# Kernel optimization log

Measured on AMD Instinct MI355X. Metric: run time of the kernel, lower is better.

The kernel has to match this reference:

```python
"""Hybrid streaming-encoder residual block (Griffin-style parallel gated merge).

Inputs: x (BATCH, SEQ, D_MODEL) float32 plus per-layer parameters stacked on a
leading DEPTH axis. Output: (BATCH, SEQ, D_MODEL).

Per layer:
  xn = RMSNorm(x)
  [sb_q|sb_k|sb_v|df_q|df_k|df_v|gate_a|gate_b] = xn @ w_in   (one combined projection)
  A = stick-breaking attention (8 heads x 128, strictly causal per frame, no PE)
  B = differential attention (4 heads, q/k halves of 128, v of 256) with QK-norm,
      ALiBi distance penalty and block-causal chunk mask (CHUNK = 64)
  m = sigmoid(gate_a) * (A @ w_branch_a) + sigmoid(gate_b) * (B @ w_branch_b)
  h = x + m @ w_out
  out = h + SwiGLU(RMSNorm(h))
"""
import math
import jax
import jax.numpy as jnp
from jax import lax
import numpy as np

D_MODEL = 2048
BATCH = 4
SEQ = 4096
DEPTH = 1

CHUNK = 64
Q_BLOCK = 128
SB_HEADS = 8
SB_HEAD_DIM = 128
SB_WIDTH = SB_HEADS * SB_HEAD_DIM
DF_HEADS = 4
DF_HEAD_DIM = 128
DF_V_DIM = 2 * DF_HEAD_DIM
DF_QK_WIDTH = DF_HEADS * 2 * DF_HEAD_DIM
DF_V_WIDTH = DF_HEADS * DF_V_DIM
D_FF = int(math.ceil(8 * D_MODEL / 3 / 256) * 256)
IN_WIDTH = 3 * SB_WIDTH + 2 * DF_QK_WIDTH + DF_V_WIDTH + 2 * D_MODEL
EPS = 1e-6
SUBLN_EPS = 1e-5


def rms_norm(x, g, eps=EPS):
    xf = x.astype(jnp.float32)
    y = xf * lax.rsqrt(jnp.mean(xf * xf, axis=-1, keepdims=True) + eps)
    return (y * g.astype(jnp.float32)).astype(x.dtype)


def alibi_slopes(n_heads):
    return jnp.exp2(-8.0 * (jnp.arange(n_heads, dtype=jnp.float32) + 1.0) / n_heads)


def to_blocks(t):
    b, h, s, d = t.shape
    return t.reshape(b, h, s // Q_BLOCK, Q_BLOCK, d).transpose(2, 0, 1, 3, 4)


def from_blocks(t):
    nb, b, h, q, d = t.shape
    return t.transpose(1, 2, 0, 3, 4).reshape(b, h, nb * q, d)


def stick_breaking_attention(q, k, v):
    """q, k, v: (B, H, S, D). A[t,s] = beta_ts * prod_{s<j<t} (1 - beta_tj), s < t."""
    s_len, d = q.shape[2], q.shape[3]
    scale = 1.0 / math.sqrt(d)
    kpos = jnp.arange(s_len)

    def one_block(args):
        q_blk, i = args
        z = jnp.einsum('bhqd,bhkd->bhqk', q_blk, k).astype(jnp.float32) * scale
        qpos = i * Q_BLOCK + jnp.arange(Q_BLOCK)
        strict = kpos[None, :] < qpos[:, None]
        log_beta = jax.nn.log_sigmoid(z)
        log_one_minus = jnp.where(strict, jax.nn.log_sigmoid(-z), 0.0)
        tail = lax.cumsum(log_one_minus, axis=3, reverse=True) - log_one_minus
        w = jnp.where(strict, jnp.exp(log_beta + tail), 0.0)
        return jnp.einsum('bhqk,bhkd->bhqd', w.astype(v.dtype), v)

    nb = s_len // Q_BLOCK
    out = lax.map(one_block, (to_blocks(q), jnp.arange(nb)))
    return from_blocks(out)


def differential_attention(q1, q2, k1, k2, v, lam):
    """q*, k*: (B, H, S, DH) (already QK-normed); v: (B, H, S, 2DH); lam scalar.
    out = (softmax(q1 k1^T/sqrt(d) + bias) - lam * softmax(q2 k2^T/sqrt(d) + bias)) v
    bias = -m_h |t - s| on allowed (chunk-causal) keys, -inf elsewhere."""
    n_heads, s_len, d = q1.shape[1], q1.shape[2], q1.shape[3]
    scale = 1.0 / math.sqrt(d)
    slopes = alibi_slopes(n_heads)
    kpos = jnp.arange(s_len)

    def one_block(args):
        q1_blk, q2_blk, i = args
        qpos = i * Q_BLOCK + jnp.arange(Q_BLOCK)
        dist = jnp.abs(qpos[:, None] - kpos[None, :]).astype(jnp.float32)
        allowed = (kpos[None, :] // CHUNK) <= (qpos[:, None] // CHUNK)
        bias = jnp.where(allowed[None], -slopes[:, None, None] * dist[None], -jnp.inf)
        s1 = jnp.einsum('bhqd,bhkd->bhqk', q1_blk, k1).astype(jnp.float32) * scale + bias
        s2 = jnp.einsum('bhqd,bhkd->bhqk', q2_blk, k2).astype(jnp.float32) * scale + bias
        p = jax.nn.softmax(s1, axis=-1) - lam * jax.nn.softmax(s2, axis=-1)
        return jnp.einsum('bhqk,bhkd->bhqd', p.astype(v.dtype), v)

    nb = s_len // Q_BLOCK
    out = lax.map(one_block, (to_blocks(q1), to_blocks(q2), jnp.arange(nb)))
    return from_blocks(out)


def setup_inputs(seed: int = 0) -> dict:
    key = jax.random.key(seed)
    ks = jax.random.split(key, 18)
    f32 = jnp.float32

    def w(k, fan_in, fan_out):
        return jax.random.normal(k, (DEPTH, fan_in, fan_out), f32) * fan_in ** -0.5

    def gain(k, n):
        return 1.0 + 0.01 * jax.random.normal(k, (DEPTH, n), f32)

    return {
        "x": jax.random.normal(ks[0], (BATCH, SEQ, D_MODEL), f32),
        "norm1_g": gain(ks[1], D_MODEL),
        "w_in": w(ks[2], D_MODEL, IN_WIDTH),
        "q_norm_g": gain(ks[3], DF_HEAD_DIM),
        "k_norm_g": gain(ks[4], DF_HEAD_DIM),
        "lambda_q1": 0.1 * jax.random.normal(ks[5], (DEPTH, DF_HEAD_DIM), f32),
        "lambda_k1": 0.1 * jax.random.normal(ks[6], (DEPTH, DF_HEAD_DIM), f32),
        "lambda_q2": 0.1 * jax.random.normal(ks[7], (DEPTH, DF_HEAD_DIM), f32),
        "lambda_k2": 0.1 * jax.random.normal(ks[8], (DEPTH, DF_HEAD_DIM), f32),
        "subln_g": gain(ks[9], DF_V_DIM),
        "w_branch_a": w(ks[10], SB_WIDTH, D_MODEL),
        "w_branch_b": w(ks[11], DF_V_WIDTH, D_MODEL),
        "w_out": w(ks[12], D_MODEL, D_MODEL),
        "norm2_g": gain(ks[13], D_MODEL),
        "w_ffn_gate": w(ks[14], D_MODEL, D_FF),
        "w_ffn_up": w(ks[15], D_MODEL, D_FF),
        "w_ffn_down": w(ks[16], D_FF, D_MODEL),
    }


def reference(x, norm1_g, w_in, q_norm_g, k_norm_g, lambda_q1, lambda_k1, lambda_q2,
              lambda_k2, subln_g, w_branch_a, w_branch_b, w_out, norm2_g,
              w_ffn_gate, w_ffn_up, w_ffn_down):
    b, s, _ = x.shape
    split_points = np.cumsum([SB_WIDTH, SB_WIDTH, SB_WIDTH, DF_QK_WIDTH, DF_QK_WIDTH,
                              DF_V_WIDTH, D_MODEL]).tolist()
    for layer in range(DEPTH):
        lambda_init = 0.8 - 0.6 * math.exp(-0.3 * layer)

        xn = rms_norm(x, norm1_g[layer])
        proj = jnp.einsum('bsd,de->bse', xn, w_in[layer])
        sb_q, sb_k, sb_v, df_q, df_k, df_v, gate_a, gate_b = jnp.split(proj, split_points, axis=-1)

        heads_a = lambda t: t.reshape(b, s, SB_HEADS, SB_HEAD_DIM).transpose(0, 2, 1, 3)
        out_a = stick_breaking_attention(heads_a(sb_q), heads_a(sb_k), heads_a(sb_v))
        out_a = out_a.transpose(0, 2, 1, 3).reshape(b, s, SB_WIDTH)

        dq = df_q.reshape(b, s, DF_HEADS, 2, DF_HEAD_DIM).transpose(3, 0, 2, 1, 4)
        dk = df_k.reshape(b, s, DF_HEADS, 2, DF_HEAD_DIM).transpose(3, 0, 2, 1, 4)
        dq = rms_norm(dq, q_norm_g[layer])
        dk = rms_norm(dk, k_norm_g[layer])
        dv = df_v.reshape(b, s, DF_HEADS, DF_V_DIM).transpose(0, 2, 1, 3)
        lam = (jnp.exp(jnp.sum(lambda_q1[layer] * lambda_k1[layer]).astype(jnp.float32))
               - jnp.exp(jnp.sum(lambda_q2[layer] * lambda_k2[layer]).astype(jnp.float32))
               + lambda_init)
        out_b = differential_attention(dq[0], dq[1], dk[0], dk[1], dv, lam)
        out_b = rms_norm(out_b, subln_g[layer], SUBLN_EPS) * (1.0 - lambda_init)
        out_b = out_b.transpose(0, 2, 1, 3).reshape(b, s, DF_V_WIDTH)

        merged = (jax.nn.sigmoid(gate_a) * jnp.einsum('bse,ed->bsd', out_a, w_branch_a[layer])
                  + jax.nn.sigmoid(gate_b) * jnp.einsum('bse,ed->bsd', out_b, w_branch_b[layer]))
        x = x + jnp.einsum('bsd,de->bse', merged, w_out[layer])

        hn = rms_norm(x, norm2_g[layer])
        hidden = (jax.nn.silu(jnp.einsum('bsd,df->bsf', hn, w_ffn_gate[layer]))
                  * jnp.einsum('bsd,df->bsf', hn, w_ffn_up[layer]))
        x = x + jnp.einsum('bsf,fd->bsd', hidden, w_ffn_down[layer])
    return x
```

## Files before the change

### kernel.hip

```cpp
#include <hip/hip_runtime.h>
#include <hip/hip_cooperative_groups.h>
#include <cstdio>
namespace cg = cooperative_groups;

#ifndef FAST_GEMM
#define FAST_GEMM 0x1F2
#endif
#ifndef FAST_ATTN
#define FAST_ATTN 1
#endif
#ifndef REPEAT_MASK
#define REPEAT_MASK 0x000
#endif
#ifndef ONE_LAUNCH
#define ONE_LAUNCH 1
#endif

#define LAS __attribute__((address_space(3)))
typedef unsigned short bf16_t;
typedef short bf16x8 __attribute__((ext_vector_type(8)));
typedef float f32x4 __attribute__((ext_vector_type(4)));
typedef float f32x2 __attribute__((ext_vector_type(2)));
typedef unsigned u32x4 __attribute__((ext_vector_type(4)));
typedef unsigned u32x2 __attribute__((ext_vector_type(2)));
// ... 4 lines not shown
constexpr float QK_SCALE = 0.08838834764831845f;

constexpr size_t WS_WIN = 0;
constexpr size_t WS_WA = WS_WIN + (size_t)INW * DM * 2;
constexpr size_t WS_WB = WS_WA + (size_t)DM * 1024 * 2;
constexpr size_t WS_WOUT = WS_WB + (size_t)DM * 1024 * 2;
constexpr size_t WS_WGU = WS_WOUT + (size_t)DM * DM * 2;
constexpr size_t WS_WDN = WS_WGU + (size_t)2 * DFF * DM * 2;
constexpr size_t WS_XN = WS_WDN + (size_t)DM * DFF * 2;
constexpr size_t WS_QKV = WS_XN + (size_t)T * DM * 2;
constexpr size_t WS_GATES = WS_QKV + (size_t)T * QKVW * 2;
constexpr size_t WS_SSQ = WS_GATES + (size_t)T * GW * 2;
constexpr size_t WS_BAR = WS_SSQ + (size_t)T * 32 * 4;
constexpr size_t WS_BAR_BYTES = 16384;
constexpr size_t WS_END = WS_BAR + WS_BAR_BYTES;
constexpr size_t WS_TMP_OFF = WS_QKV + (size_t)T * DM * 2;

__device__ __forceinline__ float bf2f(bf16_t b) { return __uint_as_float(((unsigned)b) << 16); }
__device__ __forceinline__ bf16_t f2bf(float f) { unsigned u = __float_as_uint(f); u += 0x7FFFu + ((u >> 16) & 1u); return (bf16_t)(u >> 16); }
typedef __bf16 bf16x2_t __attribute__((ext_vector_type(2)));
__device__ __forceinline__ unsigned cvt_pk_bf16(float lo, float hi) { f32x2 v = {lo, hi}; bf16x2_t b = __builtin_convertvector(v, bf16x2_t); return __builtin_bit_cast(unsigned, b); }
__device__ __forceinline__ float fast_sigmoid(float v) { return __builtin_amdgcn_rcpf(1.0f + __builtin_amdgcn_exp2f(-1.4426950408889634f * v)); }

struct Args { const float* in[17]; float* out; unsigned char* ws; int ph_lo, ph_hi; };

__device__ __forceinline__ u32x4 pack8(const float* v) { u32x4 w; w.x = cvt_pk_bf16(v[0], v[1]); w.y = cvt_pk_bf16(v[2], v[3]); w.z = cvt_pk_bf16(v[4], v[5]); w.w = cvt_pk_bf16(v[6], v[7]); return w; }

struct EpiProj {
    bf16_t* qkv; bf16_t* gates; const float* gq; const float* gk;
    struct Pre {};
    __device__ __forceinline__ Pre preload(int, int, int, int) const { return Pre{}; }
    __device__ __forceinline__ void finish(int row, int pn, int within, const float* a, const float* b, const Pre&) const { (*this)(row, pn, within, a, b, 0.f); }
    __device__ __forceinline__ float rowctx(int) const { return 0.f; }
    __device__ __forceinline__ void operator()(int row, int pn, int within, const float* a, const float* b, float) const {
        const int c = pn * 256 + within;
        if (c < QKVW) { *(u32x4*)(qkv + (size_t)row * QKVW + c) = pack8(a); *(u32x4*)(qkv + (size_t)row * QKVW + c + 128) = pack8(b); }
        else { float sa[8], sb[8];
#pragma unroll
            for (int j = 0; j < 8; ++j) { sa[j] = fast_sigmoid(a[j]); sb[j] = fast_sigmoid(b[j]); }
            *(u32x4*)(gates + (size_t)row * GW + (c - QKVW)) = pack8(sa); *(u32x4*)(gates + (size_t)row * GW + (c - QKVW) + 128) = pack8(sb); }
    }
};
struct EpiMerge {
    const bf16_t* gates; bf16_t* merged;
    __device__ __forceinline__ float rowctx(int) const { return 0.f; }
    __device__ __forceinline__ void midk(int row, int pn, int within, float* a, float* b) const {
// ... 159 lines not shown
        for (int m = 0; m < 4; ++m) { const int rl = ai * HALF + wr * 64 + m * 16 + fr; PG8_GATHER(ai, m);
            const f32x4 pa = *(const LAS f32x4*)(P + (rl * 2 + 0) * 4), pb = *(const LAS f32x4*)(P + (rl * 2 + 1) * 4);
            const float ra = 1.0f / sqrtf(((pa[0] + pa[1]) + (pa[2] + pa[3])) * (1.0f / 128.0f) + EPS), rb = 1.0f / sqrtf(((pb[0] + pb[1]) + (pb[2] + pb[3])) * (1.0f / 128.0f) + EPS);
#pragma unroll
            for (int j = 0; j < 4; ++j) { a[j] *= ra * g0[j]; a[4 + j] *= ra * g1[j]; b[j] *= rb * g0[j]; b[4 + j] *= rb * g1[j]; }
            E(u.pm * BM + rl, u.pn, within, a, b, 0.f); }
}

__device__ __forceinline__ void run_epi_out(const EpiOut& E, float* ssq, const f32x4 (&acc)[2][2][4][2], const Unit& u, int wr, int wc, int fr, int fq) {
    asm volatile("" : "+v"(fr), "+v"(fq));
    const int within = wc * 32 + fq * 8; const float* gp = E.g2 + u.pn * 256 + within;
    const f32x4 g[4] = {*(const f32x4*)gp, *(const f32x4*)(gp + 4), *(const f32x4*)(gp + 128), *(const f32x4*)(gp + 132)};
#pragma unroll
    for (int ai = 0; ai < 2; ++ai) { const int row0 = u.pm * BM + ai * HALF + wr * 64 + fr; EpiOut::Pre pre[4];
#pragma unroll
        for (int m = 0; m < 4; ++m) pre[m] = E.preload(row0 + m * 16, u.pn, within, fq);
#pragma unroll
        for (int m = 0; m < 4; ++m) { PG8_GATHER(ai, m); float ss = E.finish_ss(row0 + m * 16, u.pn, within, a, b, pre[m], g);
            ss += __shfl_xor(ss, 16); ss += __shfl_xor(ss, 32);
            if (fq == 0) ssq[(size_t)(row0 + m * 16) * 32 + u.pn * 4 + wc] = ss; } }
}

template <class Epi, bool IS_OUT, bool MIDK = false, bool ALIGN = false, bool QKN = ALIGN>
__device__ __forceinline__ void gemm_phase(LAS unsigned char* lds, const Gemm g, const StaticOrder& S, const Epi& E, float* ssq) {
    const int tid = threadIdx.x, wid = __builtin_amdgcn_readfirstlane(tid >> 6), lane = tid & 63, wr = wid >> 2, wc = wid & 3, fr = lane & 15, fq = lane >> 4;
    const int K = g.K, nt = K / BK;
    unsigned voffA[2], voffB[2];
#pragma unroll
    for (int i = 0; i < 2; ++i) { int R, C; stage_rc(tid * 16 + i * 8192, R, C); const int Rb = (R & ~31) + perm32(R & 31);
        voffA[i] = (unsigned)(R * g.lda + C) * 2u; voffB[i] = (unsigned)(Rb * g.ldb + C) * 2u; }
    const size_t kstep = (size_t)(BK * 2);
    const size_t hstepA = (size_t)HALF * g.lda * 2, hstepB = (size_t)HALF * g.ldb * 2;
    const size_t tstepA = 2 * hstepA, tstepB = 2 * hstepB;
    const unsigned ldsw = (unsigned)wid * 1024u;
    const int aoff = lds_byte(wr * 64 + fr, fq * 8), boff = lds_byte(wc * 32 + fr, fq * 8);
#define PG8_SA(b, h) (((b) * 2 + (h)) * HTB)
#define PG8_SB(b, h) ((4 + (b) * 2 + (h)) * HTB)
#define PG8_STAGE(bufoff, gbase, voff) do { _Pragma("unroll") for (int _i = 0; _i < 2; ++_i) \
        __builtin_amdgcn_global_load_lds((const unsigned*)((const char*)(gbase) + (voff)[_i]), (LAS unsigned*)(lds + (bufoff) + ldsw + _i * 8192), 16, 0, 0); } while (0)
#define PG8_LDA(dst, b, h) do { _Pragma("unroll") for (int m = 0; m < 4; ++m) _Pragma("unroll") for (int k = 0; k < 2; ++k) dst[m][k] = *(const LAS bf16x8*)(lds + PG8_SA(b, h) + aoff + m * 2048 + k * 1024); } while (0)
#define PG8_LDB(dst, b, h) do { _Pragma("unroll") for (int n = 0; n < 2; ++n) _Pragma("unroll") for (int k = 0; k < 2; ++k) dst[n][k] = *(const LAS bf16x8*)(lds + PG8_SB(b, h) + boff + n * 2048 + k * 1024); } while (0)
#define PG8_MMA(ai, bj, At, Bt) do { __builtin_amdgcn_s_setprio(1); _Pragma("unroll") for (int m = 0; m < 4; ++m) _Pragma("unroll") for (int n = 0; n < 2; ++n) _Pragma("unroll") for (int k = 0; k < 2; ++k) \
        acc[ai][bj][m][n] = __builtin_amdgcn_mfma_f32_16x16x32_bf16(Bt[n][k], At[m][k], acc[ai][bj][m][n], 0, 0, 0); __builtin_amdgcn_s_setprio(0); } while (0)
#define PG8_WAIT_V(n) asm volatile("s_waitcnt vmcnt(" #n ")" ::: "memory")
#define PG8_WAIT_L(n) asm volatile("s_waitcnt lgkmcnt(" #n ")" ::: "memory")
#define PG8_BAR __builtin_amdgcn_s_barrier()
#define PG8_SCHED __builtin_amdgcn_sched_barrier(0)
    Unit cur, nxt; int ui = 0;
// ... 107 lines not shown
        WAITL(4); MM2(2, o[2]); TR4(4, 0, 16384);
        WAITL(4); MM2(3, o[3]); TR4(5, 1, 16384);
        WAITL(4); MM2(4, o[4]); TR4(6, 2, 16384);
        WAITL(4); MM2(5, o[5]); TR4(7, 3, 16384);
        WAITL(4); MM2(6, o[6]);
        WAITL(0); MM2(7, o[7]);
    } else {
        WAITL(4); MM2(2, o[2]);
        WAITL(0); MM2(3, o[3]);
    }
    __builtin_amdgcn_sched_barrier(0);
#undef PKV
#undef TR4
#undef MM2
#undef WAITL
}
template <int HB> __device__ __forceinline__ void qkt_h(f32x16& p, const LAS unsigned char* Ks, const bf16x8* qr, int r32, int hi) {
    p = f32x16{};
    __builtin_amdgcn_s_setprio(1);
#pragma unroll
    for (int d0 = 0; d0 < 8; ++d0) { const int cb = (d0 * 16 + hi * 8) * 2;
        const bf16x8 b0 = *(const LAS bf16x8*)(Ks + KSWZ(32 * HB + r32, cb));
        p = __builtin_amdgcn_mfma_f32_32x32x16_bf16(b0, qr[d0], p, 0, 0, 0);
        }
    __builtin_amdgcn_s_setprio(0);
}
__device__ __forceinline__ void pack_ph(const f32x16& p, bf16x8& paA, bf16x8& paB) {
#define PK4(P, BASE, OUT) do { unsigned a0 = cvt_pk_bf16(P[BASE + 0], P[BASE + 1]), a1 = cvt_pk_bf16(P[BASE + 2], P[BASE + 3]);   \
    unsigned b0 = cvt_pk_bf16(P[BASE + 4], P[BASE + 5]), b1 = cvt_pk_bf16(P[BASE + 6], P[BASE + 7]);                              \
    auto r0 = __builtin_amdgcn_permlane32_swap(a0, b0, false, false); auto r1 = __builtin_amdgcn_permlane32_swap(a1, b1, false, false); \
    u32x4 w = {r0[0], r1[0], r0[1], r1[1]}; OUT = __builtin_bit_cast(bf16x8, w); } while (0)
    PK4(p, 0, paA); PK4(p, 8, paB);
#undef PK4
}
__device__ __forceinline__ float half_sum(float v) { auto rr = __builtin_amdgcn_permlane32_swap(__float_as_uint(v), __float_as_uint(v), false, false); return __uint_as_float(rr[0]) + __uint_as_float(rr[1]); }
__device__ __forceinline__ float half_max(float v) { auto rr = __builtin_amdgcn_permlane32_swap(__float_as_uint(v), __float_as_uint(v), false, false); return fmaxf(__uint_as_float(rr[0]), __uint_as_float(rr[1])); }

template <bool MASK> __device__ __forceinline__ void sb_weights(f32x16& p, float& Rp, int tq, int hi) {
    f32x16 om;
#pragma unroll
    for (int r = 0; r < 16; ++r) {
        const float z = fmaxf(p[r] * C2, -120.0f); const float e = __builtin_amdgcn_exp2f(-z); float beta = __builtin_amdgcn_rcpf(1.0f + e); float omr = e * beta;
        if (MASK) { const bool ok = crow(r, hi) < tq; beta = ok ? beta : 0.f; omr = ok ? omr : 1.0f; }
        p[r] = beta; om[r] = omr; }
    float sfx = Rp;
#define SBGRP(g) do { const float Pg = (om[4 * g] * om[4 * g + 1]) * (om[4 * g + 2] * om[4 * g + 3]); \
        auto rr = __builtin_amdgcn_permlane32_swap(__float_as_uint(Pg), __float_as_uint(Pg), false, false); const float Pl = __uint_as_float(rr[0]), Ph = __uint_as_float(rr[1]); \
        const float t3 = sfx * (hi == 0 ? Ph : 1.0f), t2 = t3 * om[4 * g + 3], t1 = t2 * om[4 * g + 2], t0 = t1 * om[4 * g + 1]; \
        p[4 * g + 3] *= t3; p[4 * g + 2] *= t2; p[4 * g + 1] *= t1; p[4 * g] *= t0; sfx *= Pl * Ph; } while (0)
    SBGRP(3); SBGRP(2); SBGRP(1); SBGRP(0);
#undef SBGRP
    Rp = sfx;
}

struct Offs { unsigned k[2], v[2]; };
__device__ __forceinline__ Offs make_offs(int wid, int lane) { Offs o;
#pragma unroll
    for (int q = 0; q < 2; ++q) { const int n = (q * 8 + wid) * 64 + lane;
        { const int row = n >> 4, cs = (n & 15) ^ (row & 7); o.k[q] = (unsigned)(row * LDQ + cs * 8); }
        { const int sub = n >> 5, within = n & 31, kkr = within >> 2, cw = (within & 3) * 8, kk = (sub >> 2) * 8 + kkr, c = (sub & 3) * 32 + cw;
          const int kx = (kk & ~0xC) | ((kk & 4) << 1) | ((kk & 8) >> 1); o.v[q] = (unsigned)(kx * LDQ + c); } }
    return o; }
#define DMA16(gp, ldsoff) __builtin_amdgcn_global_load_lds((const unsigned*)(gp), (LAS unsigned*)(lds + (ldsoff)), 16, 0, 0)
#define ATT_SYNC() do { asm volatile("s_waitcnt vmcnt(0) lgkmcnt(0)" ::: "memory"); __builtin_amdgcn_s_barrier(); asm volatile("" ::: "memory"); } while (0)

__device__ __forceinline__ void sb_unit(LAS unsigned char* lds, const bf16_t* qkv, bf16_t* attout, int b, int h, int qb, int wid, int lane) {
    int r32 = lane & 31, hi = lane >> 5; const int ldsbase = (int)(unsigned)(unsigned long)lds;
    const bf16_t* base = qkv + (size_t)b * SEQ * LDQ; const bf16_t* Kp = base + 1024 + h * 128; const bf16_t* Vp = base + 2048 + h * 128;
    const int q0 = qb * 256 + wid * 32;
    bf16x8 qr[8]; { const bf16_t* Qw = base + (size_t)(q0 + r32) * LDQ + h * 128 + hi * 8;
#pragma unroll
        for (int d0 = 0; d0 < 8; ++d0) qr[d0] = *(const bf16x8*)(Qw + d0 * 16); }
    f32x16 o[4] = {}; float Rp = 1.0f;
    const int jmax = qb * 4 + 3, nt = jmax + 1, jjdiag = qb * 8 + wid;
    LAS int* flags = (LAS int*)(lds + SCR_OFF) + 516;
#define SB_ISSUE(j, bo) do { int ln_ = lane; asm volatile("" : "+v"(ln_)); const Offs of = make_offs(wid, ln_); const size_t g0 = (size_t)(j) * 64 * LDQ; _Pragma("unroll") for (int q = 0; q < 2; ++q) { \
        DMA16(Kp + g0 + of.k[q], (bo) + (q * 8 + wid) * 1024); DMA16(Vp + g0 + of.v[q], (bo) + 16384 + (q * 8 + wid) * 1024); } } while (0)
    ATT_SYNC();
    SB_ISSUE(jmax, 0);
    bool done = false;
    for (int it = 0; it < nt; ++it) { const int j = jmax - it, bo = (it & 1) * STAGE;
        ATT_SYNC();
        if (it > 0) { const LAS int* f = flags + ((it - 1) & 1) * 8; const int all = f[0] & f[1] & f[2] & f[3] & f[4] & f[5] & f[6] & f[7]; if (__builtin_amdgcn_readfirstlane(all)) break; }
        if (it + 1 < nt) SB_ISSUE(j - 1, STAGE - bo);
        const int vb = ldsbase + bo + 16384 + v_rd_base(lane);
        if (!done && 2 * j + 1 <= jjdiag) { f32x16 p; qkt_h<1>(p, lds + bo, qr, r32, hi);
            if (2 * j + 1 == jjdiag) sb_weights<true>(p, Rp, r32, hi); else sb_weights<false>(p, Rp, 0, hi);
            bf16x8 paA, paB; pack_ph(p, paA, paB); pv_pipe<1, false>(o, vb, paA, paB); }
        if (!done && 2 * j <= jjdiag) { f32x16 p; qkt_h<0>(p, lds + bo, qr, r32, hi);
            if (2 * j == jjdiag) sb_weights<true>(p, Rp, r32, hi); else sb_weights<false>(p, Rp, 0, hi);
            bf16x8 paA, paB; pack_ph(p, paA, paB); pv_pipe<0, false>(o, vb, paA, paB);
            done = __all(Rp < 1e-35f); }
        if (lane == 0) flags[(it & 1) * 8 + wid] = done ? 1 : 0;
    }
#undef SB_ISSUE
    asm volatile("" : "+v"(hi), "+v"(r32));
    bf16_t* op = attout + (size_t)(b * SEQ + q0 + 4 * hi) * DM + h * 128 + r32;
#pragma unroll
    for (int r = 0; r < 16; ++r) {
#pragma unroll
        for (int d0 = 0; d0 < 4; ++d0) op[d0 * 32] = f2bf(o[d0][r]);
        op += ((r & 3) == 3 ? 5 : 1) * DM; asm volatile("" : "+v"(op) :: "memory"); }
}

__device__ __forceinline__ void df_unit(LAS unsigned char* lds, const bf16_t* qkv, bf16_t* attout, const float* subg, int b, int h, int qb, int wid, int lane) {
    int r32 = lane & 31, hi = lane >> 5; const int wq = wid & 3, jsel = wid >> 2; const int ldsbase = (int)(unsigned)(unsigned long)lds;
    const bf16_t* base = qkv + (size_t)b * SEQ * LDQ; const bf16_t* K1p = base + 4096 + h * 256; const bf16_t* Vp = base + 5120 + h * 256;
    const int q0 = qb * 128 + wq * 32;
    bf16x8 qr[8]; { const bf16_t* Qw = base + (size_t)(q0 + r32) * LDQ + 3072 + h * 256 + jsel * 128 + hi * 8;
#pragma unroll
        for (int d0 = 0; d0 < 8; ++d0) qr[d0] = *(const bf16x8*)(Qw + d0 * 16); }
    f32x16 o[8] = {}; float m = -1e30f, l = 0.f;
    const float slope2 = __builtin_amdgcn_exp2f(-2.0f * (float)(h + 1)) * LOG2E;
    const int jmax = qb * 2 + 1, nt = jmax + 1, jlast = qb * 2 + (wq >> 1);
    LAS float* al_l = (LAS float*)(lds + SCR_OFF) + wid * 64; LAS float* li_l = al_l + 32;
#define DF_ISSUE(j, bo) do { int ln_ = lane; asm volatile("" : "+v"(ln_)); const Offs of = make_offs(wid, ln_); const size_t g0 = (size_t)(j) * 64 * LDQ; _Pragma("unroll") for (int q = 0; q < 2; ++q) { \
        DMA16(K1p + g0 + of.k[q], (bo) + (q * 8 + wid) * 1024); DMA16(K1p + 128 + g0 + of.k[q], (bo) + 16384 + (q * 8 + wid) * 1024); \
        DMA16(Vp + g0 + of.v[q], (bo) + 32768 + (q * 8 + wid) * 1024); DMA16(Vp + 128 + g0 + of.v[q], (bo) + 49152 + (q * 8 + wid) * 1024); } } while (0)
    ATT_SYNC();
    DF_ISSUE(jmax, 0);
    for (int it = 0; it < nt; ++it) { const int j = jmax - it, bo = (it & 1) * STAGE;
        ATT_SYNC();
        if (it + 1 < nt) DF_ISSUE(j - 1, STAGE - bo);
        if (j <= jlast) {
            const int vb = ldsbase + bo + 32768 + v_rd_base(lane);
#define DF_HALF(HB) do { __builtin_amdgcn_sched_barrier(0); f32x16 p; qkt_h<HB>(p, lds + bo + jsel * 16384, qr, r32, hi); \
            const float tq = (float)(q0 + r32 - j * 64 - 32 * HB); float pmax = -1e30f; \
            _Pragma("unroll") for (int r = 0; r < 16; ++r) { p[r] = fmaf(p[r], C2, -slope2 * fabsf(tq - (float)crow(r, hi))); pmax = fmaxf(pmax, p[r]); } \
            pmax = half_max(pmax); \
            if (__any(pmax > m)) { const float mn = fmaxf(m, pmax), alpha = __builtin_amdgcn_exp2f(m - mn); m = mn; l *= alpha; \
                if (hi == 0) al_l[r32] = alpha; asm volatile("s_waitcnt lgkmcnt(0)" ::: "memory"); \
                _Pragma("unroll") for (int r = 0; r < 16; ++r) { const float a = al_l[crow(r, hi)]; _Pragma("unroll") for (int d = 0; d < 8; ++d) o[d][r] *= a; } } \
            float ps = 0.f; \
            _Pragma("unroll") for (int r = 0; r < 16; ++r) { p[r] = __builtin_amdgcn_exp2f(p[r] - m); ps += p[r]; } \
            l += half_sum(ps); \
            bf16x8 paA, paB; pack_ph(p, paA, paB); pv_pipe<HB, true>(o, vb, paA, paB); } while (0)
            DF_HALF(1); DF_HALF(0);
#undef DF_HALF
        }
    }
#undef DF_ISSUE
    asm volatile("" : "+v"(hi), "+v"(r32));
    if (hi == 0) li_l[r32] = (jsel == 1 ? ((LAS float*)(lds + SCR_OFF))[512] : 1.0f) / l; asm volatile("s_waitcnt lgkmcnt(0)" ::: "memory");
#pragma unroll
    for (int r = 0; r < 16; ++r) { const float sc = li_l[crow(r, hi)];
#pragma unroll
        for (int d = 0; d < 8; ++d) o[d][r] *= sc; }
    ATT_SYNC();
    LAS float* xb = (LAS float*)lds + wq * (32 * 256);
    if (jsel == 1) {
#pragma unroll
        for (int r = 0; r < 16; ++r) {
#pragma unroll
            for (int d = 0; d < 8; ++d) xb[crow(r, hi) * 256 + d * 32 + r32] = o[d][r]; } }
    ATT_SYNC();
    if (jsel == 0) {
        bf16_t* op = attout + (size_t)(b * SEQ + q0 + 4 * hi) * DM + 1024 + h * 256 + r32; const LAS float* xr = xb + (4 * hi) * 256 + r32;
#pragma unroll
        for (int r = 0; r < 16; ++r) { const int rowc = (r & 3) + 8 * (r >> 2); float ss = 0.f;
#pragma unroll
            for (int d = 0; d < 8; ++d) { o[d][r] -= xr[rowc * 256 + d * 32]; ss += o[d][r] * o[d][r]; }
            ss += __shfl_xor(ss, 1); ss += __shfl_xor(ss, 2); ss += __shfl_xor(ss, 4); ss += __shfl_xor(ss, 8); ss += __shfl_xor(ss, 16);
            const float rstd = (1.0f - LAMBDA_INIT) / sqrtf(ss * (1.0f / 256.0f) + SUBLN_EPS);
#pragma unroll
            for (int d = 0; d < 8; ++d) op[d * 32] = f2bf(o[d][r] * rstd * subg[d * 32 + r32]);
            op += ((r & 3) == 3 ? 5 : 1) * DM; asm volatile("" : "+v"(op) :: "memory"); } }
}

__device__ void phase_attn(const Args& A, LAS unsigned char* lds) {
    const int wid = __builtin_amdgcn_readfirstlane(threadIdx.x >> 6), lane = threadIdx.x & 63;
    const bf16_t* qkv = (const bf16_t*)(A.ws + WS_QKV); bf16_t* attout = (bf16_t*)(A.ws + WS_XN);
    float s1 = A.in[5][lane] * A.in[6][lane] + A.in[5][lane + 64] * A.in[6][lane + 64], s2 = A.in[7][lane] * A.in[8][lane] + A.in[7][lane + 64] * A.in[8][lane + 64];
#pragma unroll
    for (int o = 32; o >= 1; o >>= 1) { s1 += __shfl_xor(s1, o); s2 += __shfl_xor(s2, o); }
    const float lam = expf(s1) - expf(s2) + LAMBDA_INIT;
    ((LAS float*)(lds + SCR_OFF))[512] = lam;
    const int G = gridDim.x, c = blockIdx.x;
    for (int u = c; u < 256; u += G)
        for (int k = 0; k < 2; ++k) { const int v = k ? u : 511 - u, qb = v >> 4, bh = v & 15; df_unit(lds, qkv, attout, A.in[9], bh >> 2, bh & 3, qb, wid, lane); }
    for (int u = c; u < 512; u += G) { const int qb = u >> 5, bh = u & 31; sb_unit(lds, qkv, attout, bh >> 3, bh & 7, qb, wid, lane); }
    ATT_SYNC();
}
#undef DMA16
#undef KSWZ
}

__device__ __forceinline__ void transpose_tile(const float* W, int K, int N, bf16_t* Bt, int ldb, int mode, int tk, int tn, float* tile  ) {
    const int tid = threadIdx.x;
    { const int r = tid >> 4, c4 = (tid & 15) * 4;
#pragma unroll
      for (int hh = 0; hh < 2; ++hh) { const int rr = r + hh * 32; const f32x4 v = *(const f32x4*)(W + (size_t)(tk * 64 + rr) * N + tn * 64 + c4);
          tile[rr * 65 + c4] = v[0]; tile[rr * 65 + c4 + 1] = v[1]; tile[rr * 65 + c4 + 2] = v[2]; tile[rr * 65 + c4 + 3] = v[3]; } }
    __syncthreads();
    { const int n = tid >> 3, k8 = (tid & 7) * 8; float v[8];
#pragma unroll
      for (int j = 0; j < 8; ++j) v[j] = tile[(k8 + j) * 65 + n];
      const int ng = tn * 64 + n; const int row = mode == 0 ? ng : ((ng >> 7) * 256 + (mode - 1) * 128 + (ng & 127));
      *(u32x4*)(Bt + (size_t)row * ldb + tk * 64 + k8) = pack8(v); }
    __syncthreads();
}
__device__ void phase_prep(const Args& A, float* ldsf) {
    unsigned char* ws = A.ws;
    struct Job { const float* W; int K, N; bf16_t* Bt; int ldb, mode; };
// ... 31 lines not shown
        const float rstd = 1.0f / sqrtf(ss * (1.0f / 128.0f) + EPS); const float* g = (grp < 8 ? gq : gk) + l16 * 8;
#pragma unroll
        for (int j = 0; j < 8; ++j) v[j] = v[j] * rstd * g[j];
        *(u32x4*)p = pack8(v);
    }
}

#define XB_TMO      128
#define XB_XCNT(j)  (256  + 64 * (j))
#define XB_XSUB(j)  (1280 + 64 * (j))
#define XB_XGEN(j)  (2304 + 64 * (j))
#define XB_TOP      3328
#define XB_TOPGEN   3392
#define XCD_BAR_WORDS 3456
#define XB_SPIN_CAP (1u << 18)

__device__ __forceinline__ unsigned xb_ld(unsigned* p)              { return __hip_atomic_load(p, __ATOMIC_RELAXED, __HIP_MEMORY_SCOPE_AGENT); }
__device__ __forceinline__ unsigned xb_add(unsigned* p, unsigned v) { return __hip_atomic_fetch_add(p, v, __ATOMIC_RELAXED, __HIP_MEMORY_SCOPE_AGENT); }
__device__ __forceinline__ unsigned xb_xcc_id() { return (unsigned)__builtin_amdgcn_s_getreg((3 << 11) | 20) & 0xFu; }
#define XB_SPIN(cond, bar) do { unsigned _sp = 0; while (cond) { __builtin_amdgcn_s_sleep(1); \
    if ((++_sp & 255u) == 0u) { if (xb_ld(&(bar)[XB_TMO])) break; if (_sp > XB_SPIN_CAP) { atomicAdd(&(bar)[XB_TMO], 1u); break; } } } } while (0)

struct XcdBarrier {
    unsigned* bar; unsigned x;
    volatile LAS unsigned* st;
};

__device__ __forceinline__ XcdBarrier xcd_barrier_post(unsigned* bar, volatile LAS unsigned* st) {
    XcdBarrier b; b.bar = bar; b.x = xb_xcc_id(); b.st = st;
    if (threadIdx.x == 0) (void)xb_add(&bar[XB_XCNT(b.x)], 1u);
    return b;
}
__device__ __forceinline__ void xcd_barrier_complete(unsigned* bar, unsigned x, unsigned& nloc, unsigned& nx) {
    const unsigned G = gridDim.x * gridDim.y * gridDim.z;
    unsigned sum, cnt, mine, sp = 0u;
    for (;;) {
        sum = 0u; cnt = 0u; mine = 0u;
#pragma unroll
        for (unsigned j = 0; j < 16; ++j) { const unsigned c = xb_ld(&bar[XB_XCNT(j)]); sum += c; cnt += (c > 0u) ? 1u : 0u; mine = (j == x) ? c : mine; }
        if (sum == G) break;
        __builtin_amdgcn_s_sleep(1);
        if ((++sp & 255u) == 0u) { if (xb_ld(&bar[XB_TMO])) break; if (sp > XB_SPIN_CAP) { atomicAdd(&bar[XB_TMO], 1u); break; } }
    }
    nloc = mine > 0u ? mine : 1u; nx = cnt > 0u ? cnt : 1u;
}

__device__ __forceinline__ void xcd_barrier(const XcdBarrier& b) {
    asm volatile("s_waitcnt vmcnt(0)" ::: "memory");
    __syncthreads();
    if (threadIdx.x == 0) {
        unsigned* bar = b.bar;
        __builtin_amdgcn_s_waitcnt(0);
        unsigned nloc = b.st[0], nx = b.st[1];
        if (nloc == 0u) { xcd_barrier_complete(bar, b.x, nloc, nx); b.st[0] = nloc; b.st[1] = nx; }
        const unsigned old = xb_add(&bar[XB_XSUB(b.x)], 1u);
        const unsigned gen = old / nloc;
        if (old + 1u == (gen + 1u) * nloc) {
            __builtin_amdgcn_fence(__ATOMIC_RELEASE, "agent");
            asm volatile("s_waitcnt vmcnt(0)" ::: "memory");
            const unsigned og = xb_add(&bar[XB_TOP], 1u);
            const unsigned tg = og / nx;
            if (og + 1u == (tg + 1u) * nx) xb_add(&bar[XB_TOPGEN], 1u);
            else XB_SPIN(xb_ld(&bar[XB_TOPGEN]) == tg, bar);
            __builtin_amdgcn_fence(__ATOMIC_ACQUIRE, "agent");
            xb_add(&bar[XB_XGEN(b.x)], 1u);
            asm volatile("s_waitcnt vmcnt(0)" ::: "memory");
        } else {
            XB_SPIN(xb_ld(&bar[XB_XGEN(b.x)]) == gen, bar);
            __builtin_amdgcn_fence(__ATOMIC_ACQUIRE, "agent");
            asm volatile("s_waitcnt vmcnt(0)" ::: "memory");
        }
    }
    __syncthreads();
}


__device__ __forceinline__ void naive_sb_body(const bf16_t* qkv, bf16_t* att, int bx, int by, int bz, int tx);
__device__ __forceinline__ void naive_df_body(const bf16_t* qkv, float* tmp, int bx, int by, int bz, int tx);
__device__ __forceinline__ void naive_df_combine_body(const float* tmp, const float* lq1, const float* lk1, const float* lq2, const float* lk2, const float* subg, bf16_t* att, int idx);
__global__ void __launch_bounds__(NTHREADS, 2) mega(Args args) {
    extern __shared__ __attribute__((aligned(16))) unsigned char lds[];
    cg::grid_group grid = cg::this_grid();
    unsigned char* ws = args.ws; const int lo = args.ph_lo, hi = args.ph_hi;
    LAS unsigned char* ldsl = (LAS unsigned char*)lds;
    volatile LAS unsigned* xb_st = (volatile LAS unsigned*)(ldsl + att::SCR_OFF) + 560;
    if (threadIdx.x == 0) { xb_st[0] = 0u; xb_st[1] = 0u; }
    __syncthreads();
    XcdBarrier xbar = xcd_barrier_post((unsigned*)(ws + WS_BAR), xb_st);
    if (args.ph_lo < 0) grid.sync();
#define IN(k) (lo <= (k) && (k) < hi)
#define SEAM(k) do { if (IN(k) && IN((k) + 1)) xcd_barrier(xbar); } while (0)
    if (IN(0)) { for (int rep = 0; rep < 1 + (REPEAT_MASK & 1); ++rep) phase_prep(args, (float*)lds); } SEAM(0);
    if (IN(1)) { pg8::Gemm g{(const bf16_t*)(ws + WS_XN), (const bf16_t*)(ws + WS_WIN), T, INW, DM, DM, DM}; pg8::StaticOrder S; S.init(T, INW, gridDim.x, blockIdx.x, 24);
        EpiProj E{(bf16_t*)(ws + WS_QKV), (bf16_t*)(ws + WS_GATES), args.in[3], args.in[4]}; pg8::gemm_phase<EpiProj, false, false, true>(ldsl, g, S, E, nullptr); } SEAM(1);
    if (IN(3)) {
#if FAST_ATTN
        att::phase_attn(args, ldsl);
#else
        const int wv = threadIdx.x >> 6, tx = threadIdx.x & 63;
        for (int vb = blockIdx.x * 8 + wv; vb < 64 * 32 * NBATCH; vb += gridDim.x * 8) naive_df_body((const bf16_t*)(ws + WS_QKV), args.out, 63 - (vb & 63), (vb >> 6) & 31, vb >> 11, tx);
        for (int vb = blockIdx.x * 8 + wv; vb < 64 * 16 * NBATCH; vb += gridDim.x * 8) naive_sb_body((const bf16_t*)(ws + WS_QKV), (bf16_t*)(ws + WS_XN), 63 - (vb & 63), (vb >> 6) & 15, vb >> 10, tx);
        grid.sync();
        for (int idx = blockIdx.x * NTHREADS + threadIdx.x; idx < T * 4; idx += gridDim.x * NTHREADS) naive_df_combine_body(args.out, args.in[5], args.in[6], args.in[7], args.in[8], args.in[9], (bf16_t*)(ws + WS_XN), idx);
#endif
    }
    SEAM(3);
    if (IN(4)) { pg8::Gemm g{(const bf16_t*)(ws + WS_XN), (const bf16_t*)(ws + WS_WA), T, DM, DM, DM, DM}; pg8::StaticOrder S; S.init(T, DM, gridDim.x, blockIdx.x);
        EpiMerge E{(const bf16_t*)(ws + WS_GATES), (bf16_t*)(ws + WS_QKV)}; pg8::gemm_phase<EpiMerge, false, true, true, false>(ldsl, g, S, E, nullptr); } SEAM(4);
    if (IN(6)) { pg8::Gemm g{(const bf16_t*)(ws + WS_QKV), (const bf16_t*)(ws + WS_WOUT), T, DM, DM, DM, DM}; pg8::StaticOrder S; S.init(T, DM, gridDim.x, blockIdx.x);
        EpiOut E{args.in[0], args.in[13], args.out, (bf16_t*)(ws + WS_XN), (bf16_t*)(ws + WS_GATES)};   pg8::gemm_phase<EpiOut, true, false, true, false>(ldsl, g, S, E, (float*)(ws + WS_SSQ)); } SEAM(6);
    if (IN(7)) { pg8::Gemm g{(const bf16_t*)(ws + WS_XN), (const bf16_t*)(ws + WS_WGU), T, 2 * DFF, DM, DM, DM}; pg8::StaticOrder S; S.init(T, 2 * DFF, gridDim.x, blockIdx.x);
        EpiFfn1 E{(const float*)(ws + WS_SSQ), (bf16_t*)(ws + WS_QKV)}; for (int rep = 0; rep < 1 + ((REPEAT_MASK >> 7) & 1); ++rep) pg8::gemm_phase<EpiFfn1, false, false, true, false>(ldsl, g, S, E, nullptr); } SEAM(7);
    if (IN(8)) { pg8::Gemm g{(const bf16_t*)(ws + WS_QKV), (const bf16_t*)(ws + WS_WDN), T, DM, DFF, DFF, DFF}; pg8::StaticOrder S; S.init(T, DM, gridDim.x, blockIdx.x);
        EpiFfn2 E{args.out, (const bf16_t*)(ws + WS_GATES)}; pg8::gemm_phase<EpiFfn2, false, false, true, false>(ldsl, g, S, E, nullptr); }
#undef IN
#undef SEAM
}

template <class Epi>
__global__ void __launch_bounds__(256) naive_gemm(const bf16_t* A, int lda, const bf16_t* Bt, int ldb, int K, Epi E) {
    const int row = blockIdx.x * 256 + threadIdx.x, pn = blockIdx.y >> 4, within = (blockIdx.y & 15) * 8;
    float a[8], b[8];
#pragma unroll
    for (int j = 0; j < 8; ++j) { a[j] = 0.f; b[j] = 0.f; }
    const bf16_t* Ar = A + (size_t)row * lda; const bf16_t* Ba = Bt + (size_t)(pn * 256 + within) * ldb; const bf16_t* Bb = Ba + (size_t)128 * ldb;
    for (int k = 0; k < K; k += 8) {
        const u32x4 aw = *(const u32x4*)(Ar + k); const unsigned ax[4] = {aw.x, aw.y, aw.z, aw.w}; float av[8];
#pragma unroll
        for (int j = 0; j < 4; ++j) { av[2 * j] = __uint_as_float(ax[j] << 16); av[2 * j + 1] = __uint_as_float(ax[j] & 0xffff0000u); }
#pragma unroll
        for (int j = 0; j < 8; ++j) {
            const u32x4 b0 = *(const u32x4*)(Ba + (size_t)j * ldb + k), b1 = *(const u32x4*)(Bb + (size_t)j * ldb + k); const unsigned x0[4] = {b0.x, b0.y, b0.z, b0.w}, x1[4] = {b1.x, b1.y, b1.z, b1.w};
#pragma unroll
            for (int q = 0; q < 4; ++q) { a[j] += av[2 * q] * __uint_as_float(x0[q] << 16) + av[2 * q + 1] * __uint_as_float(x0[q] & 0xffff0000u);
                b[j] += av[2 * q] * __uint_as_float(x1[q] << 16) + av[2 * q + 1] * __uint_as_float(x1[q] & 0xffff0000u); } }
    }
    E(row, pn, within, a, b, E.rowctx(row));
// ... 115 lines not shown
```

Measured before the change: 2.077 ms.

## Early-exit steep ALiBi diff-attention heads and rebalance attention work split

For the two differential-attention heads with the steepest ALiBi slopes, each wave bounds the largest possible remaining logit from the query norm and the maximum k-norm gain. Waves stop when further key blocks fall below exp(-150) of the running max, and the block exits once all eight waves agree through LDS flags. The grid is split in half: one half runs the two shallow-slope heads, the other runs the early-exiting heads plus the stick-breaking units, to even out load. Smaller tweaks make wave ids, lane ids and slopes uniform or scalar and add a scheduling barrier in the QK^T loop. The bound only drops contributions that are negligible in fp32, but the rebalanced split may be uneven.

```diff
diff --git a/kernel.hip b/kernel.hip
--- a/kernel.hip
+++ b/kernel.hip
@@ -50,6 +50,7 @@
 __device__ __forceinline__ unsigned cvt_pk_bf16(float lo, float hi) { f32x2 v = {lo, hi}; bf16x2_t b = __builtin_convertvector(v, bf16x2_t); return __builtin_bit_cast(unsigned, b); }
 __device__ __forceinline__ float fast_sigmoid(float v) { return __builtin_amdgcn_rcpf(1.0f + __builtin_amdgcn_exp2f(-1.4426950408889634f * v)); }
 
+__device__ __forceinline__ int lane_now() { int x; asm volatile("v_mbcnt_lo_u32_b32 %0, -1, 0\n\tv_mbcnt_hi_u32_b32 %0, -1, %0" : "=v"(x)); return x; }
 struct Args { const float* in[17]; float* out; unsigned char* ws; int ph_lo, ph_hi; };
 
 __device__ __forceinline__ u32x4 pack8(const float* v) { u32x4 w; w.x = cvt_pk_bf16(v[0], v[1]); w.y = cvt_pk_bf16(v[2], v[3]); w.z = cvt_pk_bf16(v[4], v[5]); w.w = cvt_pk_bf16(v[6], v[7]); return w; }
@@ -255,8 +256,8 @@
 }
 
 template <class Epi, bool IS_OUT, bool MIDK = false, bool ALIGN = false, bool QKN = ALIGN>
-__device__ __forceinline__ void gemm_phase(LAS unsigned char* lds, const Gemm g, const StaticOrder& S, const Epi& E, float* ssq) {
-    const int tid = threadIdx.x, wid = __builtin_amdgcn_readfirstlane(tid >> 6), lane = tid & 63, wr = wid >> 2, wc = wid & 3, fr = lane & 15, fq = lane >> 4;
+__device__ __forceinline__ void gemm_phase(LAS unsigned char* lds, const Gemm g, const StaticOrder& S, const Epi& E, float* ssq, int wid_in) {
+    const int wid = wid_in, lane = lane_now(), tid = wid * 64 + lane, wr = wid >> 2, wc = wid & 3, fr = lane & 15, fq = lane >> 4;
     const int K = g.K, nt = K / BK;
     unsigned voffA[2], voffB[2];
 #pragma unroll
@@ -410,7 +411,7 @@
     for (int d0 = 0; d0 < 8; ++d0) { const int cb = (d0 * 16 + hi * 8) * 2;
         const bf16x8 b0 = *(const LAS bf16x8*)(Ks + KSWZ(32 * HB + r32, cb));
         p = __builtin_amdgcn_mfma_f32_32x32x16_bf16(b0, qr[d0], p, 0, 0, 0);
-        }
+        if (d0 == 3) __builtin_amdgcn_sched_barrier(0); }
     __builtin_amdgcn_s_setprio(0);
 }
 __device__ __forceinline__ void pack_ph(const f32x16& p, bf16x8& paA, bf16x8& paB) {
@@ -452,8 +453,8 @@
 #define DMA16(gp, ldsoff) __builtin_amdgcn_global_load_lds((const unsigned*)(gp), (LAS unsigned*)(lds + (ldsoff)), 16, 0, 0)
 #define ATT_SYNC() do { asm volatile("s_waitcnt vmcnt(0) lgkmcnt(0)" ::: "memory"); __builtin_amdgcn_s_barrier(); asm volatile("" ::: "memory"); } while (0)
 
-__device__ __forceinline__ void sb_unit(LAS unsigned char* lds, const bf16_t* qkv, bf16_t* attout, int b, int h, int qb, int wid, int lane) {
-    int r32 = lane & 31, hi = lane >> 5; const int ldsbase = (int)(unsigned)(unsigned long)lds;
+__device__ __forceinline__ void sb_unit(LAS unsigned char* lds, const bf16_t* qkv, bf16_t* attout, int b, int h, int qb, int wid, int) {
+    const int lane = lane_now(); int r32 = lane & 31, hi = lane >> 5; const int ldsbase = (int)(unsigned)(unsigned long)lds;
     const bf16_t* base = qkv + (size_t)b * SEQ * LDQ; const bf16_t* Kp = base + 1024 + h * 128; const bf16_t* Vp = base + 2048 + h * 128;
     const int q0 = qb * 256 + wid * 32;
     bf16x8 qr[8]; { const bf16_t* Qw = base + (size_t)(q0 + r32) * LDQ + h * 128 + hi * 8;
@@ -491,27 +492,39 @@
         op += ((r & 3) == 3 ? 5 : 1) * DM; asm volatile("" : "+v"(op) :: "memory"); }
 }
 
-__device__ __forceinline__ void df_unit(LAS unsigned char* lds, const bf16_t* qkv, bf16_t* attout, const float* subg, int b, int h, int qb, int wid, int lane) {
-    int r32 = lane & 31, hi = lane >> 5; const int wq = wid & 3, jsel = wid >> 2; const int ldsbase = (int)(unsigned)(unsigned long)lds;
+__device__ __forceinline__ void df_unit(LAS unsigned char* lds, const bf16_t* qkv, bf16_t* attout, const float* subg, int b_, int h_, int qb_, int wid, int) {
+    const int b = __builtin_amdgcn_readfirstlane(b_), h = __builtin_amdgcn_readfirstlane(h_), qb = __builtin_amdgcn_readfirstlane(qb_);
+    const int lane = lane_now(); int r32 = lane & 31, hi = lane >> 5; const int wq = wid & 3, jsel = wid >> 2; const int ldsbase = (int)(unsigned)(unsigned long)lds;
     const bf16_t* base = qkv + (size_t)b * SEQ * LDQ; const bf16_t* K1p = base + 4096 + h * 256; const bf16_t* Vp = base + 5120 + h * 256;
     const int q0 = qb * 128 + wq * 32;
     bf16x8 qr[8]; { const bf16_t* Qw = base + (size_t)(q0 + r32) * LDQ + 3072 + h * 256 + jsel * 128 + hi * 8;
 #pragma unroll
         for (int d0 = 0; d0 < 8; ++d0) qr[d0] = *(const bf16x8*)(Qw + d0 * 16); }
     f32x16 o[8] = {}; float m = -1e30f, l = 0.f;
-    const float slope2 = __builtin_amdgcn_exp2f(-2.0f * (float)(h + 1)) * LOG2E;
+    const float slope2 = __uint_as_float(__builtin_amdgcn_readfirstlane(__float_as_uint(__builtin_amdgcn_exp2f(-2.0f * (float)(h + 1)) * LOG2E)));
     const int jmax = qb * 2 + 1, nt = jmax + 1, jlast = qb * 2 + (wq >> 1);
     LAS float* al_l = (LAS float*)(lds + SCR_OFF) + wid * 64; LAS float* li_l = al_l + 32;
+    LAS int* flags = (LAS int*)(lds + SCR_OFF) + 516;
+    const bool can_exit = h < 2;
+    if (can_exit) { float qn = 0.f;
+#pragma unroll
+        for (int d0 = 0; d0 < 8; ++d0) { const u32x4 w = __builtin_bit_cast(u32x4, qr[d0]); const unsigned ww[4] = {w.x, w.y, w.z, w.w};
+#pragma unroll
+            for (int e = 0; e < 4; ++e) { const float a = __uint_as_float(ww[e] << 16), c_ = __uint_as_float(ww[e] & 0xffff0000u); qn += a * a + c_ * c_; } }
+        qn = half_sum(qn);
+        if (hi == 0) li_l[r32] = sqrtf(qn) * ((LAS float*)(lds + SCR_OFF))[513]; }
 #define DF_ISSUE(j, bo) do { int ln_ = lane; asm volatile("" : "+v"(ln_)); const Offs of = make_offs(wid, ln_); const size_t g0 = (size_t)(j) * 64 * LDQ; _Pragma("unroll") for (int q = 0; q < 2; ++q) { \
         DMA16(K1p + g0 + of.k[q], (bo) + (q * 8 + wid) * 1024); DMA16(K1p + 128 + g0 + of.k[q], (bo) + 16384 + (q * 8 + wid) * 1024); \
         DMA16(Vp + g0 + of.v[q], (bo) + 32768 + (q * 8 + wid) * 1024); DMA16(Vp + 128 + g0 + of.v[q], (bo) + 49152 + (q * 8 + wid) * 1024); } } while (0)
     ATT_SYNC();
     DF_ISSUE(jmax, 0);
+    bool done = false;
     for (int it = 0; it < nt; ++it) { const int j = jmax - it, bo = (it & 1) * STAGE;
         ATT_SYNC();
+        if (can_exit && it > 0) { const LAS int* f = flags + ((it - 1) & 1) * 8; const int all = f[0] & f[1] & f[2] & f[3] & f[4] & f[5] & f[6] & f[7]; if (__builtin_amdgcn_readfirstlane(all)) break; }
         if (it + 1 < nt) DF_ISSUE(j - 1, STAGE - bo);
-        if (j <= jlast) {
-            const int vb = ldsbase + bo + 32768 + v_rd_base(lane);
+        if (!done && j <= jlast) {
+            int ln2_ = lane; asm volatile("" : "+v"(ln2_)); const int vb = ldsbase + bo + 32768 + v_rd_base(ln2_);
 #define DF_HALF(HB) do { __builtin_amdgcn_sched_barrier(0); f32x16 p; qkt_h<HB>(p, lds + bo + jsel * 16384, qr, r32, hi); \
             const float tq = (float)(q0 + r32 - j * 64 - 32 * HB); float pmax = -1e30f; \
             _Pragma("unroll") for (int r = 0; r < 16; ++r) { p[r] = fmaf(p[r], C2, -slope2 * fabsf(tq - (float)crow(r, hi))); pmax = fmaxf(pmax, p[r]); } \
@@ -525,7 +538,9 @@
             bf16x8 paA, paB; pack_ph(p, paA, paB); pv_pipe<HB, true>(o, vb, paA, paB); } while (0)
             DF_HALF(1); DF_HALF(0);
 #undef DF_HALF
+            if (can_exit) done = __all(li_l[r32] - slope2 * (float)(q0 + r32 - j * 64 + 1) - m < -150.0f);
         }
+        if (can_exit && lane == 0) flags[(it & 1) * 8 + wid] = done ? 1 : 0;
     }
 #undef DF_ISSUE
     asm volatile("" : "+v"(hi), "+v"(r32));
@@ -555,18 +570,26 @@
             op += ((r & 3) == 3 ? 5 : 1) * DM; asm volatile("" : "+v"(op) :: "memory"); } }
 }
 
-__device__ void phase_attn(const Args& A, LAS unsigned char* lds) {
-    const int wid = __builtin_amdgcn_readfirstlane(threadIdx.x >> 6), lane = threadIdx.x & 63;
+__device__ void phase_attn(const Args& A, LAS unsigned char* lds, int wid_in) {
+    const int wid = wid_in, lane = lane_now();
     const bf16_t* qkv = (const bf16_t*)(A.ws + WS_QKV); bf16_t* attout = (bf16_t*)(A.ws + WS_XN);
     float s1 = A.in[5][lane] * A.in[6][lane] + A.in[5][lane + 64] * A.in[6][lane + 64], s2 = A.in[7][lane] * A.in[8][lane] + A.in[7][lane + 64] * A.in[8][lane + 64];
 #pragma unroll
     for (int o = 32; o >= 1; o >>= 1) { s1 += __shfl_xor(s1, o); s2 += __shfl_xor(s2, o); }
     const float lam = expf(s1) - expf(s2) + LAMBDA_INIT;
     ((LAS float*)(lds + SCR_OFF))[512] = lam;
+    { float gk = fmaxf(fabsf(A.in[4][lane]), fabsf(A.in[4][lane + 64]));
+#pragma unroll
+      for (int o = 32; o >= 1; o >>= 1) gk = fmaxf(gk, __shfl_xor(gk, o));
+      ((LAS float*)(lds + SCR_OFF))[513] = gk * 11.3137085f * 1.02f * C2; }
     const int G = gridDim.x, c = blockIdx.x;
-    for (int u = c; u < 256; u += G)
-        for (int k = 0; k < 2; ++k) { const int v = k ? u : 511 - u, qb = v >> 4, bh = v & 15; df_unit(lds, qkv, attout, A.in[9], bh >> 2, bh & 3, qb, wid, lane); }
-    for (int u = c; u < 512; u += G) { const int qb = u >> 5, bh = u & 31; sb_unit(lds, qkv, attout, bh >> 3, bh & 7, qb, wid, lane); }
+    const int Gh = G >> 1, Gs = G - Gh; const bool g1 = c < Gh; const int i0 = g1 ? c : c - Gh, st = g1 ? Gh : Gs;
+    for (int idx = i0; idx < 128; idx += st)
+        for (int k = 0; k < 2; ++k) { int b, h, qb;
+            if (g1) { const int bh8 = idx & 7, qp = idx >> 3; b = bh8 >> 1; h = 2 + (bh8 & 1); qb = k ? qp : 31 - qp; }
+            else { b = idx & 3; h = k ? 0 : 1; qb = k ? (idx >> 2) : 31 - (idx >> 2); }
+            df_unit(lds, qkv, attout, A.in[9], b, h, qb, wid, lane); }
+    if (!g1) for (int u = i0; u < 512; u += st) { const int qb = u >> 5, bh = u & 31; sb_unit(lds, qkv, attout, bh >> 3, bh & 7, qb, wid, lane); }
     ATT_SYNC();
 }
 #undef DMA16
@@ -644,7 +667,7 @@
     if ((++_sp & 255u) == 0u) { if (xb_ld(&(bar)[XB_TMO])) break; if (_sp > XB_SPIN_CAP) { atomicAdd(&(bar)[XB_TMO], 1u); break; } } } } while (0)
 
 struct XcdBarrier {
-    unsigned* bar; unsigned x;
+    unsigned* bar; unsigned x; int wid;
     volatile LAS unsigned* st;
 };
 
@@ -670,7 +693,7 @@
 __device__ __forceinline__ void xcd_barrier(const XcdBarrier& b) {
     asm volatile("s_waitcnt vmcnt(0)" ::: "memory");
     __syncthreads();
-    if (threadIdx.x == 0) {
+    if (b.wid == 0 && lane_now() == 0) {
         unsigned* bar = b.bar;
         __builtin_amdgcn_s_waitcnt(0);
         unsigned nloc = b.st[0], nx = b.st[1];
@@ -708,16 +731,17 @@
     volatile LAS unsigned* xb_st = (volatile LAS unsigned*)(ldsl + att::SCR_OFF) + 560;
     if (threadIdx.x == 0) { xb_st[0] = 0u; xb_st[1] = 0u; }
     __syncthreads();
-    XcdBarrier xbar = xcd_barrier_post((unsigned*)(ws + WS_BAR), xb_st);
+    const int wid_s = __builtin_amdgcn_readfirstlane(threadIdx.x >> 6);
+    XcdBarrier xbar = xcd_barrier_post((unsigned*)(ws + WS_BAR), xb_st); xbar.wid = wid_s;
     if (args.ph_lo < 0) grid.sync();
 #define IN(k) (lo <= (k) && (k) < hi)
 #define SEAM(k) do { if (IN(k) && IN((k) + 1)) xcd_barrier(xbar); } while (0)
     if (IN(0)) { for (int rep = 0; rep < 1 + (REPEAT_MASK & 1); ++rep) phase_prep(args, (float*)lds); } SEAM(0);
     if (IN(1)) { pg8::Gemm g{(const bf16_t*)(ws + WS_XN), (const bf16_t*)(ws + WS_WIN), T, INW, DM, DM, DM}; pg8::StaticOrder S; S.init(T, INW, gridDim.x, blockIdx.x, 24);
-        EpiProj E{(bf16_t*)(ws + WS_QKV), (bf16_t*)(ws + WS_GATES), args.in[3], args.in[4]}; pg8::gemm_phase<EpiProj, false, false, true>(ldsl, g, S, E, nullptr); } SEAM(1);
+        EpiProj E{(bf16_t*)(ws + WS_QKV), (bf16_t*)(ws + WS_GATES), args.in[3], args.in[4]}; pg8::gemm_phase<EpiProj, false, false, true>(ldsl, g, S, E, nullptr, wid_s); } SEAM(1);
     if (IN(3)) {
 #if FAST_ATTN
-        att::phase_attn(args, ldsl);
+        att::phase_attn(args, ldsl, wid_s);
 #else
         const int wv = threadIdx.x >> 6, tx = threadIdx.x & 63;
         for (int vb = blockIdx.x * 8 + wv; vb < 64 * 32 * NBATCH; vb += gridDim.x * 8) naive_df_body((const bf16_t*)(ws + WS_QKV), args.out, 63 - (vb & 63), (vb >> 6) & 31, vb >> 11, tx);
@@ -728,13 +752,13 @@
     }
     SEAM(3);
     if (IN(4)) { pg8::Gemm g{(const bf16_t*)(ws + WS_XN), (const bf16_t*)(ws + WS_WA), T, DM, DM, DM, DM}; pg8::StaticOrder S; S.init(T, DM, gridDim.x, blockIdx.x);
-        EpiMerge E{(const bf16_t*)(ws + WS_GATES), (bf16_t*)(ws + WS_QKV)}; pg8::gemm_phase<EpiMerge, false, true, true, false>(ldsl, g, S, E, nullptr); } SEAM(4);
+        EpiMerge E{(const bf16_t*)(ws + WS_GATES), (bf16_t*)(ws + WS_QKV)}; pg8::gemm_phase<EpiMerge, false, true, true, false>(ldsl, g, S, E, nullptr, wid_s); } SEAM(4);
     if (IN(6)) { pg8::Gemm g{(const bf16_t*)(ws + WS_QKV), (const bf16_t*)(ws + WS_WOUT), T, DM, DM, DM, DM}; pg8::StaticOrder S; S.init(T, DM, gridDim.x, blockIdx.x);
-        EpiOut E{args.in[0], args.in[13], args.out, (bf16_t*)(ws + WS_XN), (bf16_t*)(ws + WS_GATES)};   pg8::gemm_phase<EpiOut, true, false, true, false>(ldsl, g, S, E, (float*)(ws + WS_SSQ)); } SEAM(6);
+        EpiOut E{args.in[0], args.in[13], args.out, (bf16_t*)(ws + WS_XN), (bf16_t*)(ws + WS_GATES)};   pg8::gemm_phase<EpiOut, true, false, true, false>(ldsl, g, S, E, (float*)(ws + WS_SSQ), wid_s); } SEAM(6);
     if (IN(7)) { pg8::Gemm g{(const bf16_t*)(ws + WS_XN), (const bf16_t*)(ws + WS_WGU), T, 2 * DFF, DM, DM, DM}; pg8::StaticOrder S; S.init(T, 2 * DFF, gridDim.x, blockIdx.x);
-        EpiFfn1 E{(const float*)(ws + WS_SSQ), (bf16_t*)(ws + WS_QKV)}; for (int rep = 0; rep < 1 + ((REPEAT_MASK >> 7) & 1); ++rep) pg8::gemm_phase<EpiFfn1, false, false, true, false>(ldsl, g, S, E, nullptr); } SEAM(7);
+        EpiFfn1 E{(const float*)(ws + WS_SSQ), (bf16_t*)(ws + WS_QKV)}; for (int rep = 0; rep < 1 + ((REPEAT_MASK >> 7) & 1); ++rep) pg8::gemm_phase<EpiFfn1, false, false, true, false>(ldsl, g, S, E, nullptr, wid_s); } SEAM(7);
     if (IN(8)) { pg8::Gemm g{(const bf16_t*)(ws + WS_QKV), (const bf16_t*)(ws + WS_WDN), T, DM, DFF, DFF, DFF}; pg8::StaticOrder S; S.init(T, DM, gridDim.x, blockIdx.x);
-        EpiFfn2 E{args.out, (const bf16_t*)(ws + WS_GATES)}; pg8::gemm_phase<EpiFfn2, false, false, true, false>(ldsl, g, S, E, nullptr); }
+        EpiFfn2 E{args.out, (const bf16_t*)(ws + WS_GATES)}; pg8::gemm_phase<EpiFfn2, false, false, true, false>(ldsl, g, S, E, nullptr, wid_s); }
 #undef IN
 #undef SEAM
 }
```

Result: no change. 2.057 ms (-0.9%).
